# Kernel optimization log

Hardware: AMD Instinct MI355X
Metric: run time of the kernel (lower is better)

The kernel has to match this reference:

```python
import jax
import jax.numpy as jnp
from jax import lax
import numpy as np

D_MODEL = 2048
BATCH = 8
SEQ = 4096
DEPTH = 4
DEC_BATCH = 1
DEC_SEQ = 16384

HEAD_DIM = 128
LRU_WIDTH = 512
LRU_BLOCKS = 4
CONV_WIDTH = 4
CONV_LEFT = 2
LRU_C = 8.0
DIL_HEADS = 6
DIL_PATTERNS = ((128, 1), (512, 4), (2048, 16))
SWA_HEADS = 6
SWA_KV_HEADS = 2
SWA_WINDOW = 128
DIL_WIDTH = DIL_HEADS * HEAD_DIM
SWA_WIDTH = SWA_HEADS * HEAD_DIM
SWA_KV_WIDTH = SWA_KV_HEADS * HEAD_DIM
MIX_WIDTH = LRU_WIDTH + DIL_WIDTH + SWA_WIDTH
IN_SPLITS = tuple(int(c) for c in np.cumsum([LRU_WIDTH, LRU_WIDTH, DIL_WIDTH, DIL_WIDTH, DIL_WIDTH, SWA_WIDTH, SWA_KV_WIDTH]))
IN_WIDTH = IN_SPLITS[-1] + SWA_KV_WIDTH
GROUP_SPLITS = (LRU_WIDTH, LRU_WIDTH + DIL_WIDTH)
N_MEM = 256
MEM_HEADS = 4
MEM_WIDTH = MEM_HEADS * HEAD_DIM
D_FF = 4 * D_MODEL
EPS = 1e-6


def rms_norm(x, g):
    xf = x.astype(jnp.float32)
    y = xf * lax.rsqrt(jnp.mean(xf * xf, axis=-1, keepdims=True) + EPS)
    return (y * g.astype(jnp.float32)).astype(x.dtype)


def alibi_slopes(n):
    return jnp.asarray([2.0 ** (-8.0 * (i + 1) / n) for i in range(n)], dtype=jnp.float32)


def banded_attention(q, k, v, window, dist_scale, slopes):
    b, L, hq, dh = q.shape
    hkv = k.shape[2]
    rep = hq // hkv
    w = window
    nb = -(-L // w)
    lp = nb * w
    qb = jnp.pad(q, ((0, 0), (0, lp - L), (0, 0), (0, 0))).reshape(b, nb, w, hkv, rep, dh)
    pad_kv = ((0, 0), (w, lp - L + w), (0, 0), (0, 0))

    def key_blocks(t):
        tp = jnp.pad(t, pad_kv)
        return jnp.concatenate([tp[:, o * w:o * w + lp].reshape(b, nb, w, hkv, dh) for o in range(3)], axis=2)

    kb = key_blocks(k)
    vb = key_blocks(v)
    scores = jnp.einsum('bnqgrd,bnkgd->bngrqk', qb, kb, preferred_element_type=jnp.float32) * (dh ** -0.5)
    qi = jnp.arange(w)[:, None]
    kj = jnp.arange(3 * w)[None, :]
    rel = kj - w - qi
    k_pos = jnp.arange(nb)[:, None, None] * w + kj[None] - w
    valid = (jnp.abs(rel)[None] <= w) & (k_pos >= 0) & (k_pos < L)
    dist = (dist_scale * jnp.abs(rel)).astype(jnp.float32)
    bias = -slopes.reshape(hkv, rep)[:, :, None, None] * dist[None, None]
    logits = jnp.where(valid[None, :, None, None], scores + bias[None, None], -jnp.inf)
    m = jnp.max(logits, axis=-1)
    p = jnp.exp(logits - m[..., None])
    s = jnp.sum(p, axis=-1)
    o = jnp.einsum('bngrqk,bnkgd->bnqgrd', p.astype(v.dtype), vb, preferred_element_type=jnp.float32)
    o = o / s.transpose(0, 1, 4, 2, 3)[..., None]
    o = o.reshape(b, lp, hq, dh)[:, :L].astype(q.dtype)
    m = m.transpose(0, 1, 4, 2, 3).reshape(b, lp, hq)[:, :L]
    s = s.transpose(0, 1, 4, 2, 3).reshape(b, lp, hq)[:, :L]
    return o, m, s


def _linear_combine(c1, c2):
    a1, b1 = c1
    a2, b2 = c2
    return a1 * a2, a2 * b1 + b2


def rg_lru_mixer(xa, gate, conv_w, conv_b, wa, ba, wx, bx, lam):
    b, s, c = xa.shape
    xp = jnp.pad(xa, ((0, 0), (CONV_LEFT, CONV_WIDTH - 1 - CONV_LEFT), (0, 0)))
    xc = conv_b + sum(conv_w[j] * xp[:, j:j + s] for j in range(CONV_WIDTH))
    xc = xc.astype(jnp.float32)
    xblk = xc.reshape(b, s, LRU_BLOCKS, c // LRU_BLOCKS)
    h_total = jnp.zeros_like(xc)
    for direction in range(2):
        r = jax.nn.sigmoid(jnp.einsum('bsnd,nde->bsne', xblk, wa[direction]).reshape(b, s, c) + ba[direction])
        i = jax.nn.sigmoid(jnp.einsum('bsnd,nde->bsne', xblk, wx[direction]).reshape(b, s, c) + bx[direction])
        log_a = -LRU_C * r * jax.nn.softplus(-lam[direction].astype(jnp.float32))
        a = jnp.exp(log_a)
        u = jnp.sqrt(-jnp.expm1(2.0 * log_a)) * (i * xc)
        _, h = lax.associative_scan(_linear_combine, (a, u), axis=1, reverse=(direction == 1))
        h_total = h_total + h
    return (h_total * jax.nn.gelu(gate.astype(jnp.float32))).astype(xa.dtype)


def dilated_attention(q, k, v):
    b, s, nh, dh = q.shape
    slopes = alibi_slopes(nh)
    outs, ms, dens = [], [], []
    for window, d in DIL_PATTERNS:
        n = s // d

        def strided(t):
            return t.reshape(b, n, d, nh, dh).transpose(0, 2, 1, 3, 4).reshape(b * d, n, nh, dh)

        o, m, den = banded_attention(strided(q), strided(k), strided(v), window // (2 * d), d, slopes)
        outs.append(o.reshape(b, d, n, nh, dh).transpose(0, 2, 1, 3, 4).reshape(b, s, nh, dh))
        ms.append(m.reshape(b, d, n, nh).transpose(0, 2, 1, 3).reshape(b, s, nh))
        dens.append(den.reshape(b, d, n, nh).transpose(0, 2, 1, 3).reshape(b, s, nh))
    o = jnp.stack(outs).astype(jnp.float32)
    m = jnp.stack(ms)
    den = jnp.stack(dens)
    wgt = den * jnp.exp(m - jnp.max(m, axis=0))
    return (jnp.sum(wgt[..., None] * o, axis=0) / jnp.sum(wgt, axis=0)[..., None]).astype(q.dtype)


def windowed_gqa_sink(q, k, v, sink):
    o, m, den = banded_attention(q, k, v, SWA_WINDOW, 1, alibi_slopes(q.shape[2]))
    factor = jax.nn.sigmoid(m + jnp.log(den) - sink.astype(jnp.float32))
    return (o.astype(jnp.float32) * factor[..., None]).astype(q.dtype)


def parallel_mixer(h, w_in, conv_w, conv_b, lru_wa, lru_ba, lru_wx, lru_bx, lru_lam, swa_sink, group_norm, w_out):
    b, s, _ = h.shape
    proj = jnp.einsum('bsd,de->bse', h, w_in)
    xa, gate, qb, kb, vb, qc, kc, vc = jnp.split(proj, IN_SPLITS, axis=-1)
    ya = rg_lru_mixer(xa, gate, conv_w, conv_b, lru_wa, lru_ba, lru_wx, lru_bx, lru_lam)
    yb = dilated_attention(qb.reshape(b, s, DIL_HEADS, HEAD_DIM), kb.reshape(b, s, DIL_HEADS, HEAD_DIM),
                           vb.reshape(b, s, DIL_HEADS, HEAD_DIM)).reshape(b, s, DIL_WIDTH)
    yc = windowed_gqa_sink(qc.reshape(b, s, SWA_HEADS, HEAD_DIM), kc.reshape(b, s, SWA_KV_HEADS, HEAD_DIM),
                           vc.reshape(b, s, SWA_KV_HEADS, HEAD_DIM), swa_sink).reshape(b, s, SWA_WIDTH)
    g_a, g_b, g_c = jnp.split(group_norm, GROUP_SPLITS)
    y = jnp.concatenate([rms_norm(ya, g_a), rms_norm(yb, g_b), rms_norm(yc, g_c)], axis=-1)
    return jnp.einsum('bse,ed->bsd', y, w_out)


def memory_cross_attention(h, mem_n, w_mq, w_mk, w_mv, w_mo):
    b, s, _ = h.shape
    q = jnp.einsum('bsd,de->bse', h, w_mq).reshape(b, s, MEM_HEADS, HEAD_DIM)
    k = jnp.einsum('bmd,de->bme', mem_n, w_mk).reshape(b, -1, MEM_HEADS, HEAD_DIM)
    v = jnp.einsum('bmd,de->bme', mem_n, w_mv).reshape(b, -1, MEM_HEADS, HEAD_DIM)
    scores = jnp.einsum('bshd,bmhd->bhsm', q, k, preferred_element_type=jnp.float32) * (HEAD_DIM ** -0.5)
    p = jax.nn.softmax(scores, axis=-1)
    o = jnp.einsum('bhsm,bmhd->bshd', p.astype(v.dtype), v).reshape(b, s, MEM_WIDTH)
    return jnp.einsum('bse,ed->bsd', o, w_mo)


def squared_relu_mlp(h, w_ff1, w_ff2):
    u = jnp.square(jax.nn.relu(jnp.einsum('bsd,df->bsf', h, w_ff1)))
    return jnp.einsum('bsf,fd->bsd', u, w_ff2)


def trunk(x, mem, weights):
    (mix_norm_pre, mix_norm_post, w_in, conv_w, conv_b, lru_wa, lru_ba, lru_wx, lru_bx, lru_lam,
     swa_sink, group_norm, w_out, mem_norm_pre, mem_norm_post, mem_kv_norm, w_mq, w_mk, w_mv, w_mo,
     ffn_norm_pre, ffn_norm_post, w_ff1, w_ff2) = weights
    for l in range(DEPTH):
        y = parallel_mixer(rms_norm(x, mix_norm_pre[l]), w_in[l], conv_w[l], conv_b[l], lru_wa[l], lru_ba[l],
                           lru_wx[l], lru_bx[l], lru_lam[l], swa_sink[l], group_norm[l], w_out[l])
        x = x + rms_norm(y, mix_norm_post[l])
        y = memory_cross_attention(rms_norm(x, mem_norm_pre[l]), rms_norm(mem, mem_kv_norm[l]),
                                   w_mq[l], w_mk[l], w_mv[l], w_mo[l])
        x = x + rms_norm(y, mem_norm_post[l])
        y = squared_relu_mlp(rms_norm(x, ffn_norm_pre[l]), w_ff1[l], w_ff2[l])
        x = x + rms_norm(y, ffn_norm_post[l])
    return x


def setup_inputs(seed: int = 0) -> dict:
    key = jax.random.key(seed)
    ks = iter(jax.random.split(key, 40))

    def nrm(shape, fan_in):
        return jax.random.normal(next(ks), shape, jnp.float32) * (fan_in ** -0.5)

    def gain(shape):
        return 1.0 + 0.05 * jax.random.normal(next(ks), shape, jnp.float32)

    def small(shape, scale=0.01):
        return scale * jax.random.normal(next(ks), shape, jnp.float32)

    blk = LRU_WIDTH // LRU_BLOCKS
    x_prompt = jax.random.normal(next(ks), (BATCH, SEQ, D_MODEL), jnp.float32)
    x_sample = jax.random.normal(next(ks), (DEC_BATCH, DEC_SEQ, D_MODEL), jnp.float32)
    mem_prompt = jax.random.normal(next(ks), (BATCH, N_MEM, D_MODEL), jnp.float32)
    mem_sample = jax.random.normal(next(ks), (DEC_BATCH, N_MEM, D_MODEL), jnp.float32)
    a0 = jax.random.uniform(next(ks), (DEPTH, 2, LRU_WIDTH), jnp.float32, 0.9, 0.999)
    lru_lam = jnp.log(a0) - jnp.log1p(-a0)
    return {
        'x_prompt': x_prompt,
        'x_sample': x_sample,
        'mem_prompt': mem_prompt,
        'mem_sample': mem_sample,
        'mix_norm_pre': gain((DEPTH, D_MODEL)),
        'mix_norm_post': gain((DEPTH, D_MODEL)),
        'w_in': nrm((DEPTH, D_MODEL, IN_WIDTH), D_MODEL),
        'conv_w': nrm((DEPTH, CONV_WIDTH, LRU_WIDTH), CONV_WIDTH),
        'conv_b': small((DEPTH, LRU_WIDTH)),
        'lru_wa': nrm((DEPTH, 2, LRU_BLOCKS, blk, blk), blk),
        'lru_ba': small((DEPTH, 2, LRU_WIDTH)),
        'lru_wx': nrm((DEPTH, 2, LRU_BLOCKS, blk, blk), blk),
        'lru_bx': small((DEPTH, 2, LRU_WIDTH)),
        'lru_lam': lru_lam,
        'swa_sink': jax.random.normal(next(ks), (DEPTH, SWA_HEADS), jnp.float32),
# ... rest of the reference not shown
```

## Files before the change

### kernel.hip

```cpp
#include <hip/hip_runtime.h>
#include <cstdio>
#include <cstdint>
namespace pg8 {
#define PG8_LAS __attribute__((address_space(3)))
typedef unsigned short bf16_t;
typedef short bf16x8 __attribute__((ext_vector_type(8)));
typedef float f32x4 __attribute__((ext_vector_type(4)));
typedef unsigned u32x4 __attribute__((ext_vector_type(4)));
constexpr int BM = 256, BK = 64, HALF = 128, HTB = HALF * BK * 2  , STAGE_BYTES = 8 * HTB, NXCD = 8, WGM = 8;

__host__ __device__ __forceinline__ int lds_byte(int r, int c) { const int st = (r >> 4) * 2 + (c >> 5), rr = r & 15, cc = c & 31, ob = rr * 64 + cc * 2; return st * 1024 + (ob ^ (((ob >> 9) & 1) << 5)); }
__host__ __device__ __forceinline__ void stage_rc(int b, int& R, int& C) { const int st = b / 1024, sb = b % 1024, swz = sb ^ (((sb >> 9) & 1) << 5); R = (st >> 1) * 16 + swz / 64; C = (st & 1) * 32 + (swz % 64) / 2; }
__host__ __device__ __forceinline__ int perm32(int rho) { const int n = rho >> 4, i = rho & 15; return 8 * (i >> 2) + 4 * n + (i & 3); }

struct Unit { int pm, pn; };
struct Gemm { const bf16_t* A; const bf16_t* Bt; int M, N, K; };

struct StaticOrder {
    int nM, nN, nwg, G, c;
    __host__ __device__ void init(int M, int N, int G_, int c_) { nM = M / BM; nN = N / BM; nwg = nM * nN; G = G_; c = c_; }
    __host__ __device__ bool next(int i, Unit& u) const {
        const long L = (long)i * G + c; if (L >= nwg) return false;
        int wgid = (int)L; { const int q = nwg / NXCD, r = nwg % NXCD, xcd = wgid % NXCD, off = wgid / NXCD; wgid = (xcd < r ? xcd * (q + 1) : r * (q + 1) + (xcd - r) * q) + off; }
        const int nig = WGM * nN, gid = wgid / nig, fm = gid * WGM, gsz = (nM - fm) < WGM ? (nM - fm) : WGM;
// ... 233 lines not shown
    for (;;) {
        sum = 0u; cnt = 0u; mine = 0u;
#pragma unroll
        for (unsigned j = 0; j < 16; ++j) { const unsigned c = xb_ld(&bar[XB_XCNT(j)]); sum += c; cnt += (c > 0u) ? 1u : 0u; mine = (j == x) ? c : mine; }
        if (sum == G) break;
        __builtin_amdgcn_s_sleep(1);
        if ((++sp & 255u) == 0u) { if (xb_ld(&bar[XB_TMO])) break; if (sp > XB_SPIN_CAP) { atomicAdd(&bar[XB_TMO], 1u); break; } }
    }
    nloc = mine > 0u ? mine : 1u; nx = cnt > 0u ? cnt : 1u;
}

__device__ __forceinline__ void xcd_barrier(const XcdBarrier& b) {
    asm volatile("s_waitcnt vmcnt(0)" ::: "memory");
    __syncthreads();
    if (threadIdx.x == 0) {
        unsigned* bar = b.bar;
        __builtin_amdgcn_s_waitcnt(0);
        unsigned nloc = b.st[0], nx = b.st[1];
        if (nloc == 0u) { xcd_barrier_complete(bar, b.x, nloc, nx); b.st[0] = nloc; b.st[1] = nx; }
        const unsigned old = xb_add(&bar[XB_XSUB(b.x)], 1u);
        const unsigned gen = old / nloc;
        if (old + 1u == (gen + 1u) * nloc) {
            __builtin_amdgcn_fence(__ATOMIC_RELEASE, "agent");
            asm volatile("s_waitcnt vmcnt(0)" ::: "memory");
            const unsigned og = xb_add(&bar[XB_TOP], 1u);
            const unsigned tg = og / nx;
            if (og + 1u == (tg + 1u) * nx) xb_add(&bar[XB_TOPGEN], 1u);
            else XB_SPIN(xb_ld(&bar[XB_TOPGEN]) == tg, bar);
            __builtin_amdgcn_fence(__ATOMIC_ACQUIRE, "agent");
            xb_add(&bar[XB_XGEN(b.x)], 1u);
            asm volatile("s_waitcnt vmcnt(0)" ::: "memory");
        } else {
            XB_SPIN(xb_ld(&bar[XB_XGEN(b.x)]) == gen, bar);
            __builtin_amdgcn_fence(__ATOMIC_ACQUIRE, "agent");
            asm volatile("s_waitcnt vmcnt(0)" ::: "memory");
        }
    }
    __syncthreads();
}


__device__ __forceinline__ float wave_sum_fast(float v) {
#define DPPF(x, ctrl) __builtin_bit_cast(float, __builtin_amdgcn_update_dpp(0, __builtin_bit_cast(int, x), ctrl, 0xf, 0xf, false))
    v += DPPF(v, 0x128); v += DPPF(v, 0x124); v += DPPF(v, 0x122); v += DPPF(v, 0x121);
#undef DPPF
    const int iv = __builtin_bit_cast(int, v);
    return (__builtin_bit_cast(float, __builtin_amdgcn_readlane(iv, 0)) + __builtin_bit_cast(float, __builtin_amdgcn_readlane(iv, 16))) +
           (__builtin_bit_cast(float, __builtin_amdgcn_readlane(iv, 32)) + __builtin_bit_cast(float, __builtin_amdgcn_readlane(iv, 48)));
}
__device__ __forceinline__ float fsig(float x) { return __builtin_amdgcn_rcpf(1.f + __builtin_amdgcn_exp2f(-1.4426950408889634f * x)); }
__device__ __forceinline__ float fgelu(float x) { return x * fsig(1.5957691216057308f * (x + 0.044715f * x * x * x)); }
__device__ __forceinline__ void lru_au(float gr, float gi, float xv, float sp2, float& a, float& u) {
    const float r = fsig(gr), ig = fsig(gi); a = __builtin_amdgcn_exp2f(-r * sp2); u = __builtin_amdgcn_sqrtf(fmaxf(1.f - a * a, 0.f)) * (ig * xv); }
__device__ __forceinline__ int seq_start_row(int m) { return m < MP ? (m & ~(SEQ_P - 1)) : MP; }
__device__ __forceinline__ int seq_end_row(int m) { return m < MP ? (m & ~(SEQ_P - 1)) + SEQ_P : M; }

__device__ __forceinline__ void transpose_item(const float* W, int K, int N, bf16* WT, int row_off, LAS float* scr, int item, int lane) {
    const int nblk = N / 32, kb = item / nblk, nb = item % nblk, k0 = 64 * kb, n0 = 32 * nb;
#pragma unroll 8
    for (int i = 0; i < 32; ++i) { const int kk = 2 * i + (lane >> 5); scr[kk * 33 + (lane & 31)] = W[(size_t)(k0 + kk) * N + n0 + (lane & 31)]; }
    LDS_WAIT(); asm volatile("" ::: "memory");
    const int c = lane & 7;
#pragma unroll
    for (int j = 0; j < 4; ++j) { const int n = (lane >> 3) + 8 * j; const LAS float* s = scr + (8 * c) * 33 + n;
        v4u o; o.x = pk2(s[0 * 33], s[1 * 33]); o.y = pk2(s[2 * 33], s[3 * 33]); o.z = pk2(s[4 * 33], s[5 * 33]); o.w = pk2(s[6 * 33], s[7 * 33]);
        *(GAS v4u*)(WT + (size_t)(row_off + n0 + n) * K + k0 + 8 * c) = o; }
    LDS_WAIT(); asm volatile("" ::: "memory");
}

struct TItem { const float* W; bf16* WT; int K, N, row_off, k0, n0; const float* gk; };
__device__ __forceinline__ void titem_load(const TItem& t, int lane, f32x4 (&v)[16]) {
    const float* p = t.W + (size_t)(t.k0 + (lane >> 4)) * t.N + t.n0 + 4 * (lane & 15);
#pragma unroll
    for (int i = 0; i < 16; ++i) v[i] = __builtin_nontemporal_load((const f32x4*)(p + (size_t)(4 * i) * t.N));
}
__device__ __forceinline__ void titem_store(const TItem& t, int lane, const f32x4 (&v)[16], LAS float* scr) {
    const int r4 = lane >> 4, c4 = lane & 15;
#pragma unroll
    for (int i = 0; i < 16; ++i) { LAS float* s = scr + (4 * c4) * 65 + 4 * i + r4; const float g = t.gk ? t.gk[t.k0 + 4 * i + r4] : 1.f; s[0] = v[i].x * g; s[65] = v[i].y * g; s[130] = v[i].z * g; s[195] = v[i].w * g; }
    LDS_WAIT(); asm volatile("" ::: "memory");
    const int nn = lane >> 3, c = lane & 7;
#pragma unroll
    for (int j = 0; j < 8; ++j) { const int n = nn + 8 * j; const LAS float* s = scr + n * 65 + 8 * c;
        v4u o; o.x = cvtpk_s(s[0], s[1]); o.y = cvtpk_s(s[2], s[3]); o.z = cvtpk_s(s[4], s[5]); o.w = cvtpk_s(s[6], s[7]);
        *(v4u*)(t.WT + (size_t)(t.row_off + t.n0 + n) * t.K + t.k0 + 8 * c) = o; if (j & 1) asm volatile("" ::: "memory"); }
    LDS_WAIT(); asm volatile("" ::: "memory");
}
__device__ __forceinline__ void row_pass(const float* xin, const bf16* yrow, const float* gpost, float* xout, const float* gnext, bf16* hrow, int lane) {
    float x[32];
#pragma unroll
    for (int j = 0; j < 4; ++j) { const f32x4 a = *(const f32x4*)(xin + j * 512 + lane * 8), b = *(const f32x4*)(xin + j * 512 + lane * 8 + 4);
        x[8 * j + 0] = a.x; x[8 * j + 1] = a.y; x[8 * j + 2] = a.z; x[8 * j + 3] = a.w; x[8 * j + 4] = b.x; x[8 * j + 5] = b.y; x[8 * j + 6] = b.z; x[8 * j + 7] = b.w; }
    if (yrow) {
        float y[32]; float ss = 0.f;
#pragma unroll
        for (int j = 0; j < 4; ++j) { const v4u w = *(const v4u*)(yrow + j * 512 + lane * 8);
            y[8 * j + 0] = bflo(w.x); y[8 * j + 1] = bfhi(w.x); y[8 * j + 2] = bflo(w.y); y[8 * j + 3] = bfhi(w.y); y[8 * j + 4] = bflo(w.z); y[8 * j + 5] = bfhi(w.z); y[8 * j + 6] = bflo(w.w); y[8 * j + 7] = bfhi(w.w); }
#pragma unroll
        for (int i = 0; i < 32; ++i) ss += y[i] * y[i];
        const float rstd = rsqrtf(wave_sum_fast(ss) * (1.f / D) + EPS);
#pragma unroll
        for (int j = 0; j < 4; ++j) { const f32x4 ga = *(const f32x4*)(gpost + j * 512 + lane * 8), gb = *(const f32x4*)(gpost + j * 512 + lane * 8 + 4);
            x[8 * j + 0] += y[8 * j + 0] * rstd * ga.x; x[8 * j + 1] += y[8 * j + 1] * rstd * ga.y; x[8 * j + 2] += y[8 * j + 2] * rstd * ga.z; x[8 * j + 3] += y[8 * j + 3] * rstd * ga.w;
            x[8 * j + 4] += y[8 * j + 4] * rstd * gb.x; x[8 * j + 5] += y[8 * j + 5] * rstd * gb.y; x[8 * j + 6] += y[8 * j + 6] * rstd * gb.z; x[8 * j + 7] += y[8 * j + 7] * rstd * gb.w; }
    }
    if (xout) {
// ... 223 lines not shown
__global__ void __launch_bounds__(NWAVES * 64, 2) trunk_fwd(Args args) {
    extern __shared__ __attribute__((aligned(16))) unsigned char lds[];
    LAS unsigned char* L = (LAS unsigned char*)lds;
    volatile LAS unsigned* MISC = (volatile LAS unsigned*)(L + MISC_OFF);
    const int tid0 = threadIdx.x;
    const int G0 = gridDim.x, bid0 = blockIdx.x, wave0 = __builtin_amdgcn_readfirstlane(tid0 >> 6);
    { gu32* ctl0 = (gu32*)(args.ws + WS_CTL); (void)ctl0; }
    for (int u = tid0; u < (LDS_BYTES - LDSCTL_OFF) / 4; u += NWAVES * 64) ((LAS unsigned*)(L + LDSCTL_OFF))[u] = 0u;
    __syncthreads();
    XcdBarrier bar; bar.bar = (unsigned*)((gu32*)(args.ws + WS_CTL) + CW_BAR); bar.x = 0; bar.st = nullptr;
    if (args.sync) bar = xcd_barrier_post((unsigned*)((gu32*)(args.ws + WS_CTL) + CW_BAR), MISC + 8);
    const int lo = args.ph_lo, hi = args.ph_hi;
    const int pmask = args.mask, psync = args.sync;
#define IN(k) (((pmask >> ((k) % NP)) & 1) && lo <= (k) && (k) < hi)
#define SEAM(k) do { if (psync && lo <= (k) && (k) + 1 < hi) xcd_barrier(bar); } while (0)

#pragma unroll 1
    for (int l = 0; l < DEPTH; ++l) {
        const int pb = l * NP;
        unsigned char* ws = args.ws; float* X = args.out;
        asm volatile("" : "+s"(ws), "+s"(X));
#define PHASE_IDS() unsigned ones_ = ~0u; int wave = wave0, G = G0, bid = bid0; asm volatile("" : "+s"(ones_), "+s"(wave), "+s"(G), "+s"(bid)); const int lane = (int)__builtin_amdgcn_mbcnt_hi(ones_, __builtin_amdgcn_mbcnt_lo(ones_, 0u)); const int tid = wave * 64 + lane; const int gw = bid * NWAVES + wave, NGW = G * NWAVES; (void)lane; (void)gw; (void)NGW; (void)tid
        const float* x_prompt = args.in[0]; const float* x_sample = args.in[1]; const float* mem_prompt = args.in[2]; const float* mem_sample = args.in[3];
        bf16* WIN_T = (bf16*)(ws + WS_WIN); bf16* WOUT_T = (bf16*)(ws + WS_WOUT); bf16* WMQ_T = (bf16*)(ws + WS_WMQ); bf16* WMKV_T = (bf16*)(ws + WS_WMKV);
        bf16* WMO_T = (bf16*)(ws + WS_WMO); bf16* WG_T = (bf16*)(ws + WS_WG); bf16* W1_T = (bf16*)(ws + WS_W1); bf16* W2_T = (bf16*)(ws + WS_W2);
        bf16* MEMN = (bf16*)(ws + WS_MEMN); bf16* MEMKV = (bf16*)(ws + WS_MEMKV); float* AGG = (float*)(ws + WS_AGG2); float* BAGG = (float*)(ws + WS_CAR); float* BC = (float*)(ws + WS_CAR + 5 * MiB); float* GBIAS = (float*)(ws + WS_GBIAS);
        bf16* XC = (bf16*)((unsigned char*)X + OUT_XC); bf16* XH = (bf16*)(ws + WS_XH); float* RSTD = (float*)(ws + WS_RSTD); bf16* YBUF = (bf16*)(ws + WS_YBUF); bf16* PROJ = (bf16*)(ws + WS_PROJ);
        bf16* UBUF = (bf16*)(ws + WS_U); bf16* QBUF = (bf16*)(ws + WS_Q); bf16* OBUF = (bf16*)(ws + WS_O);
        bf16* GATES = YBUF;
        bf16* YMIX = (bf16*)((unsigned char*)X + OUT_YMIX);
        if (IN(pb + P_CONV)) { PHASE_IDS();
            LAS float* scr = (LAS float*)(L + RING_OFF + wave * 16384);
            const float* w_in = args.in[6] + (size_t)l * D * IN_W; const float* w_out = args.in[16] + (size_t)l * D * D;
            const float* w_mq = args.in[20] + (size_t)l * D * MEM_W; const float* w_mk = args.in[21] + (size_t)l * D * MEM_W; const float* w_mv = args.in[22] + (size_t)l * D * MEM_W;
            const float* w_mo = args.in[23] + (size_t)l * MEM_W * D; const float* w_ff1 = args.in[26] + (size_t)l * D * DFF; const float* w_ff2 = args.in[27] + (size_t)l * DFF * D;
            constexpr int I_IN = (D / 64) * (IN_W / 64), I_OUT = (D / 64) * (D / 64), I_MQ = (D / 64) * (MEM_W / 64), I_MO = (MEM_W / 64) * (D / 64), I_1 = (D / 64) * (DFF / 64), I_2 = (DFF / 64) * (D / 64);
            constexpr int NITEMS = I_IN + I_OUT + 3 * I_MQ + I_MO + I_1 + I_2;
#define TDECODE(t, it_) do { int r_ = (it_); \
                if (r_ < I_IN) { t.W = w_in; t.WT = WIN_T; t.K = D; t.N = IN_W; t.row_off = 0; t.gk = args.in[4] + (size_t)l * D; } \
                else if ((r_ -= I_IN) < I_OUT) { t.W = w_out; t.WT = WOUT_T; t.K = D; t.N = D; t.row_off = 0; t.gk = nullptr; } \
                else if ((r_ -= I_OUT) < I_MQ) { t.W = w_mq; t.WT = WMQ_T; t.K = D; t.N = MEM_W; t.row_off = 0; t.gk = args.in[17] + (size_t)l * D; } \
                else if ((r_ -= I_MQ) < I_MQ) { t.W = w_mk; t.WT = WMKV_T; t.K = D; t.N = MEM_W; t.row_off = 0; t.gk = nullptr; } \
                else if ((r_ -= I_MQ) < I_MQ) { t.W = w_mv; t.WT = WMKV_T; t.K = D; t.N = MEM_W; t.row_off = MEM_W; t.gk = nullptr; } \
                else if ((r_ -= I_MQ) < I_MO) { t.W = w_mo; t.WT = WMO_T; t.K = MEM_W; t.N = D; t.row_off = 0; t.gk = nullptr; } \
                else if ((r_ -= I_MO) < I_1) { t.W = w_ff1; t.WT = W1_T; t.K = D; t.N = DFF; t.row_off = 0; t.gk = args.in[24] + (size_t)l * D; } \
                else { r_ -= I_1; t.W = w_ff2; t.WT = W2_T; t.K = DFF; t.N = D; t.row_off = 0; t.gk = nullptr; } \
                const int nblk_ = t.N / 64; t.k0 = 64 * (r_ / nblk_); t.n0 = 64 * (r_ % nblk_); } while (0)
            {
                LAS float* scr64 = (LAS float*)(L + wave * 16640);
                for (int it = gw; it < NITEMS; it += NGW) { TItem ta; f32x4 va[16]; TDECODE(ta, it); titem_load(ta, lane, va); titem_store(ta, lane, va, scr64); }
            }
#undef TDECODE
            for (int i = bid * 512 + tid; i < 2048 * 64; i += G * 512) {
                const int row = i >> 6, kc = i & 63, k0 = kc * 8, gi = row >> 9, n = (row >> 7) & 3, e = row & 127;
                v4u o = (v4u){0u, 0u, 0u, 0u};
                if ((k0 >> 7) == n) {
                    const float* wsrc = ((gi & 1) ? args.in[11] : args.in[9]) + ((size_t)((l * 2 + (gi >> 1)) * 4 + n)) * 16384 + (size_t)(k0 & 127) * 128 + e;
                    o.x = pk2(wsrc[0], wsrc[128]); o.y = pk2(wsrc[256], wsrc[384]); o.z = pk2(wsrc[512], wsrc[640]); o.w = pk2(wsrc[768], wsrc[896]);
                }
                *(v4u*)(WG_T + (size_t)row * 512 + k0) = o;
            }
            for (int i = bid * 512 + tid; i < 2048; i += G * 512) { const int gi = i >> 9, c = i & 511;
                GBIAS[i] = ((gi & 1) ? args.in[12] : args.in[10])[(size_t)(l * 2 + (gi >> 1)) * 512 + c]; }
            for (int r = gw; r < MMEM; r += NGW) {
                const float* src = r < NB_P * NMEM ? mem_prompt + (size_t)r * D : mem_sample + (size_t)(r - NB_P * NMEM) * D;
                row_pass(src, nullptr, nullptr, nullptr, args.in[19] + (size_t)l * D, MEMN + (size_t)r * D, lane);
            }
            if (l == 0) rows_split<0>(x_prompt, x_sample, XH, nullptr, nullptr, RSTD, nullptr, gw, NGW, lane);
        }
        SEAM(pb + P_CONV);
        if (IN(pb + P_PROJ)) { PHASE_IDS();
            { pg8::Gemm g{XH, WIN_T, M, IN_W, D}; pg8::StaticOrder S; S.init(M, IN_W, G, bid); pg8::EpiBf16<0> E{PROJ, IN_W, nullptr, nullptr};
              pg8::gemm_phase<pg8::EpiBf16<0>, pg8::StaticOrder, true, true>(L + RING_OFF, g, S, E, tid); }
            { pg8::Gemm g{MEMN, WMKV_T, MMEM, 2 * MEM_W, D}; pg8::StaticOrder S; S.init(MMEM, 2 * MEM_W, G, (bid + 128) % G); pg8::EpiBf16<0> E{MEMKV, 2 * MEM_W, nullptr};
              pg8::gemm_phase<pg8::EpiBf16<0>, pg8::StaticOrder, true, true>(L + RING_OFF, g, S, E, tid); }
        }
        SEAM(pb + P_PROJ);
        if (IN(pb + P_XC)) { PHASE_IDS();
            const float* cw = args.in[7] + (size_t)l * 4 * LRU_W; const float* cb = args.in[8] + (size_t)l * LRU_W;
            for (int i = bid * 512 + tid; i < (M / 4) * 64; i += G * 512) {
                const int m0 = (i >> 6) * 4, c0 = (i & 63) * 8; const int s0 = seq_start_row(m0), s1 = seq_end_row(m0);
                v4u w[7];
#pragma unroll
                for (int j = 0; j < 7; ++j) { const int r = m0 + j - 2; w[j] = (r >= s0 && r < s1) ? *(const v4u*)(PROJ + (size_t)r * IN_W + C_XA + c0) : (v4u){0u, 0u, 0u, 0u}; }
                float cwv[4][8], cbv[8];
#pragma unroll
                for (int j = 0; j < 4; ++j) { const f32x4 a = *(const f32x4*)(cw + j * LRU_W + c0), b = *(const f32x4*)(cw + j * LRU_W + c0 + 4);
                    cwv[j][0] = a.x; cwv[j][1] = a.y; cwv[j][2] = a.z; cwv[j][3] = a.w; cwv[j][4] = b.x; cwv[j][5] = b.y; cwv[j][6] = b.z; cwv[j][7] = b.w; }
                { const f32x4 a = *(const f32x4*)(cb + c0), b = *(const f32x4*)(cb + c0 + 4); cbv[0] = a.x; cbv[1] = a.y; cbv[2] = a.z; cbv[3] = a.w; cbv[4] = b.x; cbv[5] = b.y; cbv[6] = b.z; cbv[7] = b.w; }
#pragma unroll
                for (int q = 0; q < 4; ++q) {
                    float acc[8];
#pragma unroll
                    for (int e = 0; e < 8; ++e) acc[e] = cbv[e];
#pragma unroll
                    for (int j = 0; j < 4; ++j) { const v4u ww = w[q + j];
                        acc[0] += cwv[j][0] * bflo(ww.x); acc[1] += cwv[j][1] * bfhi(ww.x); acc[2] += cwv[j][2] * bflo(ww.y); acc[3] += cwv[j][3] * bfhi(ww.y);
                        acc[4] += cwv[j][4] * bflo(ww.z); acc[5] += cwv[j][5] * bfhi(ww.z); acc[6] += cwv[j][6] * bflo(ww.w); acc[7] += cwv[j][7] * bfhi(ww.w); }
                    v4u o; o.x = cvtpk_s(acc[0], acc[1]); o.y = cvtpk_s(acc[2], acc[3]); o.z = cvtpk_s(acc[4], acc[5]); o.w = cvtpk_s(acc[6], acc[7]);
                    *(v4u*)(XC + (size_t)(m0 + q) * LRU_W + c0) = o;
                }
            }
        }
        SEAM(pb + P_XC);
        if (IN(pb + P_GATES)) { PHASE_IDS();
            pg8::Gemm g{XC, WG_T, M, 2048, LRU_W}; pg8::StaticOrder S; S.init(M, 2048, G, bid); pg8::EpiBf16<0> E{GATES, 2048, GBIAS};
            pg8::gemm_phase<pg8::EpiBf16<0>, pg8::StaticOrder, true, true>(L + RING_OFF, g, S, E, tid);
        }
        SEAM(pb + P_GATES);
        if (IN(pb + P_AGG)) { PHASE_IDS();
            LAS float* SA = (LAS float*)(L + RING_OFF);
            for (int wu = bid; wu < (M / 256) * 4; wu += G) {
                const int bk = wu >> 2, ci = bk * 8 + wave, c0 = (wu & 3) * 128 + 2 * lane;
                float sp[2][2];
#pragma unroll
                for (int dr = 0; dr < 2; ++dr)
#pragma unroll
                    for (int e = 0; e < 2; ++e) sp[dr][e] = 8.f * __builtin_amdgcn_logf(1.f + __builtin_amdgcn_exp2f(-1.4426950408889634f * args.in[13][(size_t)(l * 2 + dr) * 512 + c0 + e]));
                float Af[2] = {1.f, 1.f}, Hf[2] = {0.f, 0.f}, Pb[2] = {1.f, 1.f}, Hb[2] = {0.f, 0.f};
                const bf16* gp = GATES + (size_t)ci * LCH * 2048 + c0; const bf16* xp = XC + (size_t)ci * LCH * LRU_W + c0;
#pragma unroll
                for (int hh = 0; hh < 2; ++hh) {
                    unsigned rf[16], jf[16], rb[16], jb[16], xw[16];
#pragma unroll
                    for (int t = 0; t < 16; ++t) { const size_t tt = (size_t)(hh * 16 + t);
                        rf[t] = *(const unsigned*)(gp + tt * 2048); jf[t] = *(const unsigned*)(gp + tt * 2048 + 512);
                        rb[t] = *(const unsigned*)(gp + tt * 2048 + 1024); jb[t] = *(const unsigned*)(gp + tt * 2048 + 1536);
                        xw[t] = *(const unsigned*)(xp + tt * LRU_W); }
#pragma unroll
                    for (int t = 0; t < 16; ++t) {
                        float a, uu;
                        lru_au(bflo(rf[t]), bflo(jf[t]), bflo(xw[t]), sp[0][0], a, uu); Hf[0] = a * Hf[0] + uu; Af[0] *= a;
                        lru_au(bfhi(rf[t]), bfhi(jf[t]), bfhi(xw[t]), sp[0][1], a, uu); Hf[1] = a * Hf[1] + uu; Af[1] *= a;
                        lru_au(bflo(rb[t]), bflo(jb[t]), bflo(xw[t]), sp[1][0], a, uu); Hb[0] += Pb[0] * uu; Pb[0] *= a;
                        lru_au(bfhi(rb[t]), bfhi(jb[t]), bfhi(xw[t]), sp[1][1], a, uu); Hb[1] += Pb[1] * uu; Pb[1] *= a;
                    }
                }
                { LAS f32x4* s4 = (LAS f32x4*)(SA + (wave * 64 + lane) * 8); s4[0] = (f32x4){Af[0], Hf[0], Af[1], Hf[1]}; s4[1] = (f32x4){Pb[0], Hb[0], Pb[1], Hb[1]}; }
                __syncthreads();
                float Alf[2] = {1.f, 1.f}, Hlf[2] = {0.f, 0.f}, Alb[2] = {1.f, 1.f}, Hlb[2] = {0.f, 0.f};
                for (int j = 0; j < wave; ++j) { const f32x4 v = *(const LAS f32x4*)(SA + (j * 64 + lane) * 8);
                    Hlf[0] = v.x * Hlf[0] + v.y; Alf[0] *= v.x; Hlf[1] = v.z * Hlf[1] + v.w; Alf[1] *= v.z; }
                for (int j = 7; j > wave; --j) { const f32x4 v = *(const LAS f32x4*)(SA + (j * 64 + lane) * 8 + 4);
                    Hlb[0] = v.x * Hlb[0] + v.y; Alb[0] *= v.x; Hlb[1] = v.z * Hlb[1] + v.w; Alb[1] *= v.z; }
                *(f32x4*)(AGG + ((size_t)(ci * 2 + 0) * 512 + c0) * 2) = (f32x4){Alf[0], Hlf[0], Alf[1], Hlf[1]};
                *(f32x4*)(AGG + ((size_t)(ci * 2 + 1) * 512 + c0) * 2) = (f32x4){Alb[0], Hlb[0], Alb[1], Hlb[1]};
                const int sq = bk < 128 ? (bk >> 4) : 8, bis = bk < 128 ? (bk & 15) : bk - 128;
                if (wave == 7) {
#pragma unroll
                    for (int e = 0; e < 2; ++e) *(float2*)(BAGG + (((size_t)(sq * 2 + 0) * 512 + c0 + e) * 64 + bis) * 2) = make_float2(Af[e] * Alf[e], Af[e] * Hlf[e] + Hf[e]);
                }
                if (wave == 0) {
#pragma unroll
                    for (int e = 0; e < 2; ++e) *(float2*)(BAGG + (((size_t)(sq * 2 + 1) * 512 + c0 + e) * 64 + bis) * 2) = make_float2(Pb[e] * Alb[e], Pb[e] * Hlb[e] + Hb[e]);
                }
                __syncthreads();
            }
        }
        SEAM(pb + P_AGG);
        if (IN(pb + P_CARRY)) { PHASE_IDS();
            for (int id = gw; id < NSEQ * 2 * 512; id += NGW) {
                const int dr = (id >> 9) & 1, s = id >> 10, nb = s < NB_P ? SEQ_P / 256 : SEQ_S / 256;
                const int blk = dr ? nb - 1 - lane : lane; const bool ok = lane < nb;
                float A = 1.f, H = 0.f;
                if (ok) { const float2 ah = *(const float2*)(BAGG + ((size_t)id * 64 + blk) * 2); A = ah.x; H = ah.y; }
#pragma unroll
                for (int off = 1; off < 64; off <<= 1) { const int src = ((lane - off) & 63) << 2;
                    const float Ap = __builtin_bit_cast(float, __builtin_amdgcn_ds_bpermute(src, __builtin_bit_cast(int, A))), Hp = __builtin_bit_cast(float, __builtin_amdgcn_ds_bpermute(src, __builtin_bit_cast(int, H)));
                    if (lane >= off) { H = A * Hp + H; A = A * Ap; } }
                const float cin = __builtin_bit_cast(float, __builtin_amdgcn_ds_bpermute(((lane - 1) & 63) << 2, __builtin_bit_cast(int, H)));
                if (ok) BC[(size_t)id * 64 + blk] = lane == 0 ? 0.f : cin;
            }
        }
        SEAM(pb + P_CARRY);
        if (IN(pb + P_LRU)) { PHASE_IDS();
            for (int u = gw; u < NCHK * 4; u += NGW) {
                const int ci = u >> 2, c0 = (u & 3) * 128 + 2 * lane;
                const int bk = ci >> 3, sq = bk < 128 ? (bk >> 4) : 8, bis = bk < 128 ? (bk & 15) : bk - 128;
                float sp[2][2];
#pragma unroll
                for (int dr = 0; dr < 2; ++dr)
#pragma unroll
                    for (int e = 0; e < 2; ++e) sp[dr][e] = 8.f * __builtin_amdgcn_logf(1.f + __builtin_amdgcn_exp2f(-1.4426950408889634f * args.in[13][(size_t)(l * 2 + dr) * 512 + c0 + e]));
                const f32x4 lf = *(const f32x4*)(AGG + ((size_t)(ci * 2 + 0) * 512 + c0) * 2), lb = *(const f32x4*)(AGG + ((size_t)(ci * 2 + 1) * 512 + c0) * 2);
                float hf0 = lf.x * BC[((size_t)(sq * 2 + 0) * 512 + c0) * 64 + bis] + lf.y, hf1 = lf.z * BC[((size_t)(sq * 2 + 0) * 512 + c0 + 1) * 64 + bis] + lf.w;
                float hb0 = lb.x * BC[((size_t)(sq * 2 + 1) * 512 + c0) * 64 + bis] + lb.y, hb1 = lb.z * BC[((size_t)(sq * 2 + 1) * 512 + c0 + 1) * 64 + bis] + lb.w;
                const bf16* gp = GATES + (size_t)ci * LCH * 2048 + c0; const bf16* xp = XC + (size_t)ci * LCH * LRU_W + c0;
                const bf16* pp = PROJ + (size_t)ci * LCH * IN_W + C_GATE + c0; bf16* yp = YMIX + (size_t)ci * LCH * D + c0;
                float hv0[LCH], hv1[LCH]; unsigned xr[LCH];
#pragma unroll
                for (int hh = 0; hh < 2; ++hh) { unsigned rf[16], jf[16];
#pragma unroll
                  for (int t = 0; t < 16; ++t) { const size_t tt = (size_t)(hh * 16 + t); rf[t] = __builtin_nontemporal_load((const unsigned*)(gp + tt * 2048)); jf[t] = __builtin_nontemporal_load((const unsigned*)(gp + tt * 2048 + 512)); xr[hh * 16 + t] = __builtin_nontemporal_load((const unsigned*)(xp + tt * LRU_W)); }
#pragma unroll
                  for (int t = 0; t < 16; ++t) { float a, uu; const int tt = hh * 16 + t;
                    lru_au(bflo(rf[t]), bflo(jf[t]), bflo(xr[tt]), sp[0][0], a, uu); hf0 = a * hf0 + uu; hv0[tt] = hf0;
                    lru_au(bfhi(rf[t]), bfhi(jf[t]), bfhi(xr[tt]), sp[0][1], a, uu); hf1 = a * hf1 + uu; hv1[tt] = hf1; } }
#pragma unroll
                for (int hh = 1; hh >= 0; --hh) { unsigned rb[16], jb[16], gt[16];
#pragma unroll
                  for (int t = 0; t < 16; ++t) { const size_t tt = (size_t)(hh * 16 + t); rb[t] = __builtin_nontemporal_load((const unsigned*)(gp + tt * 2048 + 1024)); jb[t] = __builtin_nontemporal_load((const unsigned*)(gp + tt * 2048 + 1536)); gt[t] = *(const unsigned*)(pp + tt * IN_W); }
#pragma unroll
                  for (int t = 15; t >= 0; --t) { float a, uu; const int tt = hh * 16 + t;
                    lru_au(bflo(rb[t]), bflo(jb[t]), bflo(xr[tt]), sp[1][0], a, uu); hb0 = a * hb0 + uu;
                    lru_au(bfhi(rb[t]), bfhi(jb[t]), bfhi(xr[tt]), sp[1][1], a, uu); hb1 = a * hb1 + uu;
                    *(unsigned*)(yp + (size_t)tt * D) = pk2((hv0[tt] + hb0) * fgelu(bflo(gt[t])), (hv1[tt] + hb1) * fgelu(bfhi(gt[t]))); } }
            }
        }
        SEAM(pb + P_LRU);
        if (IN(pb + P_ATT)) { PHASE_IDS();
            LAS unsigned char* wl = L + RING_OFF + wave * 16384;
            const int vcu = (G % 8 == 0) ? (bid % 8) * (G / 8) + bid / 8 : bid;
            MakeAtt mk{PROJ, YMIX, YBUF  , (float*)(YBUF + (size_t)2 * M * 768)  , args.in[14] + l * 6};
            attn_stream<true, MakeAtt>(mk, vcu * NWAVES + wave, 24 * (M / 32), NGW, wl, lane);
        }
        SEAM(pb + P_ATT);
        if (IN(pb + P_COMB)) { PHASE_IDS();
            const float* gn = args.in[15] + (size_t)l * D;
            const bf16* OP23 = YBUF; const float* STATS = (const float*)(YBUF + (size_t)2 * M * 768);
            const int half = lane >> 5, ci = (lane & 31) * 4;
            f32x4 gB[3], gC[3], gA0, gA1;
#pragma unroll
            for (int j = 0; j < 3; ++j) { gB[j] = *(const f32x4*)(gn + 512 + (2 * j + half) * HD + ci); gC[j] = *(const f32x4*)(gn + 1280 + (2 * j + half) * HD + ci); }
            gA0 = *(const f32x4*)(gn + 8 * lane); gA1 = *(const f32x4*)(gn + 8 * lane + 4);
#define COMB_LOAD(mm, A_, B_, C_, E_, S1_, S2_, S3_, WA_) do { const bf16* yr_ = YMIX + (size_t)(mm) * D; \
                _Pragma("unroll") for (int j = 0; j < 3; ++j) { const int hh = 2 * j + half; \
                    A_[j] = *(const v2u*)(yr_ + 512 + hh * HD + ci); B_[j] = *(const v2u*)(OP23 + (size_t)(mm) * 768 + hh * HD + ci); \
                    C_[j] = *(const v2u*)(OP23 + (size_t)M * 768 + (size_t)(mm) * 768 + hh * HD + ci); E_[j] = *(const v2u*)(yr_ + 1280 + hh * HD + ci); \
                    const float* st = STATS + ((size_t)(mm) * 6 + hh) * 6; S1_[j] = *(const float2*)st; S2_[j] = *(const float2*)(st + 2); S3_[j] = *(const float2*)(st + 4); } \
                WA_ = *(const v4u*)(yr_ + 8 * lane); } while (0)
            v2u a[3], b[3], c[3], e[3]; float2 s1[3], s2[3], s3[3]; v4u wa = (v4u){0u, 0u, 0u, 0u};
#pragma unroll
            for (int j = 0; j < 3; ++j) { a[j] = b[j] = c[j] = e[j] = (v2u){0u, 0u}; s1[j] = s2[j] = s3[j] = make_float2(0.f, 1.f); }
            if (gw < M) COMB_LOAD(gw, a, b, c, e, s1, s2, s3, wa);
            for (int m = gw; m < M; m += NGW) {
                bf16* yrow = YMIX + (size_t)m * D;
                const int mn = m + NGW;
                v2u an[3], bn[3], cn[3], en[3]; float2 s1n[3], s2n[3], s3n[3]; v4u wan = (v4u){0u, 0u, 0u, 0u};
#pragma unroll
                for (int j = 0; j < 3; ++j) { an[j] = bn[j] = cn[j] = en[j] = (v2u){0u, 0u}; s1n[j] = s2n[j] = s3n[j] = make_float2(0.f, 1.f); }
                if (mn < M) COMB_LOAD(mn, an, bn, cn, en, s1n, s2n, s3n, wan);
                float vb[3][4], vc[3][4]; float ssb = 0.f, ssc = 0.f;
#pragma unroll
                for (int j = 0; j < 3; ++j) {
                    const float mm = fmaxf(s1[j].x, fmaxf(s2[j].x, s3[j].x));
                    const float w1 = s1[j].y * __builtin_amdgcn_exp2f(s1[j].x - mm), w2 = s2[j].y * __builtin_amdgcn_exp2f(s2[j].x - mm), w3 = s3[j].y * __builtin_amdgcn_exp2f(s3[j].x - mm);
                    const float inv = __builtin_amdgcn_rcpf(w1 + w2 + w3);
                    const float u1 = w1 * inv, u2 = w2 * inv, u3 = w3 * inv;
                    vb[j][0] = u1 * bflo(a[j].x) + u2 * bflo(b[j].x) + u3 * bflo(c[j].x); vb[j][1] = u1 * bfhi(a[j].x) + u2 * bfhi(b[j].x) + u3 * bfhi(c[j].x);
                    vb[j][2] = u1 * bflo(a[j].y) + u2 * bflo(b[j].y) + u3 * bflo(c[j].y); vb[j][3] = u1 * bfhi(a[j].y) + u2 * bfhi(b[j].y) + u3 * bfhi(c[j].y);
                    vc[j][0] = bflo(e[j].x); vc[j][1] = bfhi(e[j].x); vc[j][2] = bflo(e[j].y); vc[j][3] = bfhi(e[j].y);
#pragma unroll
                    for (int q = 0; q < 4; ++q) { ssb += vb[j][q] * vb[j][q]; ssc += vc[j][q] * vc[j][q]; }
                }
                float y[8] = {bflo(wa.x), bfhi(wa.x), bflo(wa.y), bfhi(wa.y), bflo(wa.z), bfhi(wa.z), bflo(wa.w), bfhi(wa.w)}; float ssa = 0.f;
#pragma unroll
                for (int q = 0; q < 8; ++q) ssa += y[q] * y[q];
                const float rb = rsqrtf(wave_sum_fast(ssb) * (1.f / 768.f) + EPS), rc = rsqrtf(wave_sum_fast(ssc) * (1.f / 768.f) + EPS), ra = rsqrtf(wave_sum_fast(ssa) * (1.f / 512.f) + EPS);
                { v4u o; o.x = cvtpk_s(y[0] * ra * gA0.x, y[1] * ra * gA0.y); o.y = cvtpk_s(y[2] * ra * gA0.z, y[3] * ra * gA0.w); o.z = cvtpk_s(y[4] * ra * gA1.x, y[5] * ra * gA1.y); o.w = cvtpk_s(y[6] * ra * gA1.z, y[7] * ra * gA1.w);
// ... 91 lines not shown
```

Before: 20.19 ms.

## Fuse RG-LRU coefficient computation into gate GEMM epilogue with interleaved layout

The gate GEMM epilogue now computes the per-step log decay and input term (log a, u) for both scan directions and stores them as packed bf16 pairs in an interleaved per-channel layout. The gate weight and bias rows are permuted to match. The aggregate and scan phases then read one 16-byte vector per step instead of separate gate and x loads, and skip the sigmoid, sqrt and softplus math they previously repeated. This removes redundant transcendental work done in both the aggregate and final scan passes and cuts global traffic, at the cost of storing log-decay and u in bf16, which may reduce numerical accuracy.

```diff
diff --git a/kernel.hip b/kernel.hip
--- a/kernel.hip
+++ b/kernel.hip
@@ -309,6 +309,36 @@
 __device__ __forceinline__ float fgelu(float x) { return x * fsig(1.5957691216057308f * (x + 0.044715f * x * x * x)); }
 __device__ __forceinline__ void lru_au(float gr, float gi, float xv, float sp2, float& a, float& u) {
     const float r = fsig(gr), ig = fsig(gi); a = __builtin_amdgcn_exp2f(-r * sp2); u = __builtin_amdgcn_sqrtf(fmaxf(1.f - a * a, 0.f)) * (ig * xv); }
+__device__ __forceinline__ void lru_lu(float gr, float gi, float xv, float sp2, float& la, float& u) {
+    const float r = fsig(gr), ig = fsig(gi); la = -r * sp2; const float a = __builtin_amdgcn_exp2f(la); u = __builtin_amdgcn_sqrtf(fmaxf(1.f - a * a, 0.f)) * (ig * xv); }
+struct EpiLU {
+    static constexpr bool PERM = true, AFTER_DRAIN = false; static constexpr int NSTORES = 16;
+    bf16* LU; const bf16* XC; const float* bias; const float* lam;
+    __device__ __forceinline__ void operator()(const pg8::f32x4 (&acc)[2][2][4][2], const pg8::Unit& u, int wr, int wc, int fr, int fq) const {
+        const int row0 = u.pm * 256 + wr * 64 + fr, col0 = u.pn * 256 + wc * 32 + 8 * fq;
+#pragma unroll
+        for (int bj = 0; bj < 2; ++bj) {
+            const int col = col0 + bj * 128, c0 = col >> 2;
+            const f32x4 b0 = *(const f32x4*)(bias + col), b1 = *(const f32x4*)(bias + col + 4);
+            float sp[2][2];
+#pragma unroll
+            for (int dr = 0; dr < 2; ++dr)
+#pragma unroll
+                for (int e = 0; e < 2; ++e) sp[dr][e] = 8.f * __builtin_amdgcn_logf(1.f + __builtin_amdgcn_exp2f(-1.4426950408889634f * lam[dr * 512 + c0 + e]));
+#pragma unroll
+            for (int ai = 0; ai < 2; ++ai)
+#pragma unroll
+                for (int m = 0; m < 4; ++m) { const size_t r = (size_t)(row0 + ai * 128 + m * 16);
+                    const unsigned xw = *(const unsigned*)(XC + r * LRU_W + c0);
+                    const f32x4 g0 = acc[ai][bj][m][0] + b0, g1 = acc[ai][bj][m][1] + b1;
+                    float laf0, lab0, laf1, lab1, uf0, ub0, uf1, ub1;
+                    lru_lu(g0.x, g0.y, bflo(xw), sp[0][0], laf0, uf0); lru_lu(g0.z, g0.w, bflo(xw), sp[1][0], lab0, ub0);
+                    lru_lu(g1.x, g1.y, bfhi(xw), sp[0][1], laf1, uf1); lru_lu(g1.z, g1.w, bfhi(xw), sp[1][1], lab1, ub1);
+                    v4u o; o.x = cvtpk_s(laf0, uf0); o.y = cvtpk_s(lab0, ub0); o.z = cvtpk_s(laf1, uf1); o.w = cvtpk_s(lab1, ub1);
+                    *(v4u*)(LU + (r * LRU_W + c0) * 4) = o; }
+        }
+    }
+};
 __device__ __forceinline__ int seq_start_row(int m) { return m < MP ? (m & ~(SEQ_P - 1)) : MP; }
 __device__ __forceinline__ int seq_end_row(int m) { return m < MP ? (m & ~(SEQ_P - 1)) + SEQ_P : M; }
 
@@ -638,7 +668,7 @@
             }
 #undef TDECODE
             for (int i = bid * 512 + tid; i < 2048 * 64; i += G * 512) {
-                const int row = i >> 6, kc = i & 63, k0 = kc * 8, gi = row >> 9, n = (row >> 7) & 3, e = row & 127;
+                const int row = i >> 6, kc = i & 63, k0 = kc * 8, gi = row & 3, cch = row >> 2, n = cch >> 7, e = cch & 127;
                 v4u o = (v4u){0u, 0u, 0u, 0u};
                 if ((k0 >> 7) == n) {
                     const float* wsrc = ((gi & 1) ? args.in[11] : args.in[9]) + ((size_t)((l * 2 + (gi >> 1)) * 4 + n)) * 16384 + (size_t)(k0 & 127) * 128 + e;
@@ -646,7 +676,7 @@
                 }
                 *(v4u*)(WG_T + (size_t)row * 512 + k0) = o;
             }
-            for (int i = bid * 512 + tid; i < 2048; i += G * 512) { const int gi = i >> 9, c = i & 511;
+            for (int i = bid * 512 + tid; i < 2048; i += G * 512) { const int gi = i & 3, c = i >> 2;
                 GBIAS[i] = ((gi & 1) ? args.in[12] : args.in[10])[(size_t)(l * 2 + (gi >> 1)) * 512 + c]; }
             for (int r = gw; r < MMEM; r += NGW) {
                 const float* src = r < NB_P * NMEM ? mem_prompt + (size_t)r * D : mem_sample + (size_t)(r - NB_P * NMEM) * D;
@@ -690,36 +720,28 @@
         }
         SEAM(pb + P_XC);
         if (IN(pb + P_GATES)) { PHASE_IDS();
-            pg8::Gemm g{XC, WG_T, M, 2048, LRU_W}; pg8::StaticOrder S; S.init(M, 2048, G, bid); pg8::EpiBf16<0> E{GATES, 2048, GBIAS};
-            pg8::gemm_phase<pg8::EpiBf16<0>, pg8::StaticOrder, true, true>(L + RING_OFF, g, S, E, tid);
+            pg8::Gemm g{XC, WG_T, M, 2048, LRU_W}; pg8::StaticOrder S; S.init(M, 2048, G, bid); EpiLU E{GATES, XC, GBIAS, args.in[13] + (size_t)l * 2 * 512};
+            pg8::gemm_phase<EpiLU, pg8::StaticOrder, true, true>(L + RING_OFF, g, S, E, tid);
         }
         SEAM(pb + P_GATES);
         if (IN(pb + P_AGG)) { PHASE_IDS();
             LAS float* SA = (LAS float*)(L + RING_OFF);
             for (int wu = bid; wu < (M / 256) * 4; wu += G) {
                 const int bk = wu >> 2, ci = bk * 8 + wave, c0 = (wu & 3) * 128 + 2 * lane;
-                float sp[2][2];
-#pragma unroll
-                for (int dr = 0; dr < 2; ++dr)
-#pragma unroll
-                    for (int e = 0; e < 2; ++e) sp[dr][e] = 8.f * __builtin_amdgcn_logf(1.f + __builtin_amdgcn_exp2f(-1.4426950408889634f * args.in[13][(size_t)(l * 2 + dr) * 512 + c0 + e]));
                 float Af[2] = {1.f, 1.f}, Hf[2] = {0.f, 0.f}, Pb[2] = {1.f, 1.f}, Hb[2] = {0.f, 0.f};
-                const bf16* gp = GATES + (size_t)ci * LCH * 2048 + c0; const bf16* xp = XC + (size_t)ci * LCH * LRU_W + c0;
+                const bf16* lp = GATES + ((size_t)ci * LCH * LRU_W + c0) * 4;
 #pragma unroll
                 for (int hh = 0; hh < 2; ++hh) {
-                    unsigned rf[16], jf[16], rb[16], jb[16], xw[16];
-#pragma unroll
-                    for (int t = 0; t < 16; ++t) { const size_t tt = (size_t)(hh * 16 + t);
-                        rf[t] = *(const unsigned*)(gp + tt * 2048); jf[t] = *(const unsigned*)(gp + tt * 2048 + 512);
-                        rb[t] = *(const unsigned*)(gp + tt * 2048 + 1024); jb[t] = *(const unsigned*)(gp + tt * 2048 + 1536);
-                        xw[t] = *(const unsigned*)(xp + tt * LRU_W); }
+                    v4u w[16];
+#pragma unroll
+                    for (int t = 0; t < 16; ++t) w[t] = *(const v4u*)(lp + (size_t)(hh * 16 + t) * (LRU_W * 4));
 #pragma unroll
                     for (int t = 0; t < 16; ++t) {
-                        float a, uu;
-                        lru_au(bflo(rf[t]), bflo(jf[t]), bflo(xw[t]), sp[0][0], a, uu); Hf[0] = a * Hf[0] + uu; Af[0] *= a;
-                        lru_au(bfhi(rf[t]), bfhi(jf[t]), bfhi(xw[t]), sp[0][1], a, uu); Hf[1] = a * Hf[1] + uu; Af[1] *= a;
-                        lru_au(bflo(rb[t]), bflo(jb[t]), bflo(xw[t]), sp[1][0], a, uu); Hb[0] += Pb[0] * uu; Pb[0] *= a;
-                        lru_au(bfhi(rb[t]), bfhi(jb[t]), bfhi(xw[t]), sp[1][1], a, uu); Hb[1] += Pb[1] * uu; Pb[1] *= a;
+                        float a;
+                        a = __builtin_amdgcn_exp2f(bflo(w[t].x)); Hf[0] = a * Hf[0] + bfhi(w[t].x); Af[0] *= a;
+                        a = __builtin_amdgcn_exp2f(bflo(w[t].z)); Hf[1] = a * Hf[1] + bfhi(w[t].z); Af[1] *= a;
+                        a = __builtin_amdgcn_exp2f(bflo(w[t].y)); Hb[0] += Pb[0] * bfhi(w[t].y); Pb[0] *= a;
+                        a = __builtin_amdgcn_exp2f(bflo(w[t].w)); Hb[1] += Pb[1] * bfhi(w[t].w); Pb[1] *= a;
                     }
                 }
                 { LAS f32x4* s4 = (LAS f32x4*)(SA + (wave * 64 + lane) * 8); s4[0] = (f32x4){Af[0], Hf[0], Af[1], Hf[1]}; s4[1] = (f32x4){Pb[0], Hb[0], Pb[1], Hb[1]}; }
@@ -763,34 +785,25 @@
             for (int u = gw; u < NCHK * 4; u += NGW) {
                 const int ci = u >> 2, c0 = (u & 3) * 128 + 2 * lane;
                 const int bk = ci >> 3, sq = bk < 128 ? (bk >> 4) : 8, bis = bk < 128 ? (bk & 15) : bk - 128;
-                float sp[2][2];
-#pragma unroll
-                for (int dr = 0; dr < 2; ++dr)
-#pragma unroll
-                    for (int e = 0; e < 2; ++e) sp[dr][e] = 8.f * __builtin_amdgcn_logf(1.f + __builtin_amdgcn_exp2f(-1.4426950408889634f * args.in[13][(size_t)(l * 2 + dr) * 512 + c0 + e]));
                 const f32x4 lf = *(const f32x4*)(AGG + ((size_t)(ci * 2 + 0) * 512 + c0) * 2), lb = *(const f32x4*)(AGG + ((size_t)(ci * 2 + 1) * 512 + c0) * 2);
                 float hf0 = lf.x * BC[((size_t)(sq * 2 + 0) * 512 + c0) * 64 + bis] + lf.y, hf1 = lf.z * BC[((size_t)(sq * 2 + 0) * 512 + c0 + 1) * 64 + bis] + lf.w;
                 float hb0 = lb.x * BC[((size_t)(sq * 2 + 1) * 512 + c0) * 64 + bis] + lb.y, hb1 = lb.z * BC[((size_t)(sq * 2 + 1) * 512 + c0 + 1) * 64 + bis] + lb.w;
-                const bf16* gp = GATES + (size_t)ci * LCH * 2048 + c0; const bf16* xp = XC + (size_t)ci * LCH * LRU_W + c0;
+                const bf16* lp = GATES + ((size_t)ci * LCH * LRU_W + c0) * 4;
                 const bf16* pp = PROJ + (size_t)ci * LCH * IN_W + C_GATE + c0; bf16* yp = YMIX + (size_t)ci * LCH * D + c0;
-                float hv0[LCH], hv1[LCH]; unsigned xr[LCH];
-#pragma unroll
-                for (int hh = 0; hh < 2; ++hh) { unsigned rf[16], jf[16];
-#pragma unroll
-                  for (int t = 0; t < 16; ++t) { const size_t tt = (size_t)(hh * 16 + t); rf[t] = __builtin_nontemporal_load((const unsigned*)(gp + tt * 2048)); jf[t] = __builtin_nontemporal_load((const unsigned*)(gp + tt * 2048 + 512)); xr[hh * 16 + t] = __builtin_nontemporal_load((const unsigned*)(xp + tt * LRU_W)); }
-#pragma unroll
-                  for (int t = 0; t < 16; ++t) { float a, uu; const int tt = hh * 16 + t;
-                    lru_au(bflo(rf[t]), bflo(jf[t]), bflo(xr[tt]), sp[0][0], a, uu); hf0 = a * hf0 + uu; hv0[tt] = hf0;
-                    lru_au(bfhi(rf[t]), bfhi(jf[t]), bfhi(xr[tt]), sp[0][1], a, uu); hf1 = a * hf1 + uu; hv1[tt] = hf1; } }
-#pragma unroll
-                for (int hh = 1; hh >= 0; --hh) { unsigned rb[16], jb[16], gt[16];
-#pragma unroll
-                  for (int t = 0; t < 16; ++t) { const size_t tt = (size_t)(hh * 16 + t); rb[t] = __builtin_nontemporal_load((const unsigned*)(gp + tt * 2048 + 1024)); jb[t] = __builtin_nontemporal_load((const unsigned*)(gp + tt * 2048 + 1536)); gt[t] = *(const unsigned*)(pp + tt * IN_W); }
-#pragma unroll
-                  for (int t = 15; t >= 0; --t) { float a, uu; const int tt = hh * 16 + t;
-                    lru_au(bflo(rb[t]), bflo(jb[t]), bflo(xr[tt]), sp[1][0], a, uu); hb0 = a * hb0 + uu;
-                    lru_au(bfhi(rb[t]), bfhi(jb[t]), bfhi(xr[tt]), sp[1][1], a, uu); hb1 = a * hb1 + uu;
-                    *(unsigned*)(yp + (size_t)tt * D) = pk2((hv0[tt] + hb0) * fgelu(bflo(gt[t])), (hv1[tt] + hb1) * fgelu(bfhi(gt[t]))); } }
+                float hv0[LCH], hv1[LCH]; v4u w[LCH]; unsigned gt[LCH];
+#pragma unroll
+                for (int hh = 0; hh < 2; ++hh) {
+#pragma unroll
+                  for (int t = 0; t < 16; ++t) { const int tt = hh * 16 + t; w[tt] = __builtin_nontemporal_load((const v4u*)(lp + (size_t)tt * (LRU_W * 4))); gt[tt] = *(const unsigned*)(pp + (size_t)tt * IN_W); }
+#pragma unroll
+                  for (int t = 0; t < 16; ++t) { const int tt = hh * 16 + t; float a;
+                    a = __builtin_amdgcn_exp2f(bflo(w[tt].x)); hf0 = a * hf0 + bfhi(w[tt].x); hv0[tt] = hf0;
+                    a = __builtin_amdgcn_exp2f(bflo(w[tt].z)); hf1 = a * hf1 + bfhi(w[tt].z); hv1[tt] = hf1; } }
+#pragma unroll
+                for (int tt = LCH - 1; tt >= 0; --tt) { float a;
+                    a = __builtin_amdgcn_exp2f(bflo(w[tt].y)); hb0 = a * hb0 + bfhi(w[tt].y);
+                    a = __builtin_amdgcn_exp2f(bflo(w[tt].w)); hb1 = a * hb1 + bfhi(w[tt].w);
+                    *(unsigned*)(yp + (size_t)tt * D) = pk2((hv0[tt] + hb0) * fgelu(bflo(gt[tt])), (hv1[tt] + hb1) * fgelu(bfhi(gt[tt]))); }
             }
         }
         SEAM(pb + P_LRU);
```

New measurement: 20.16 ms. About the same (-0.1%).
